# Kernel optimization log

Measured on AMD Instinct MI355X. Metric: run time of the kernel, lower is better.

## Reference

```python
"""Two consecutive layers of a hybrid parallel-head-group backbone for a diffusion / flow-matching generator over latent tokens.

Inputs:
  x      (BATCH, SEQ, D_MODEL)      noisy latent tokens (flattened GRID_W-wide latent grid)
  c      (BATCH, D_MODEL)           per-sample conditioning (timestep + pooled condition)
  ctx    (BATCH, CTX_LEN, D_MODEL)  context tokens, an un-noised prefix passing through the same layers
  c_ctx  (D_MODEL,)                 learned constant modulation vector for context tokens
  per-layer weights stacked over DEPTH (see setup_inputs)
Output:
  (BATCH, SEQ, D_MODEL) latent stream after DEPTH layers.

Each layer: adaLN modulation (shift, scale, gate) -> one combined input projection whose columns are
partitioned among three head groups [short gated conv | differential attention with 2-D axial rotary |
multi-scale pooling], each with its own SiLU gate path -> concatenation -> one output projection ->
DeepNorm post-LayerNorm residual x <- LN(alpha * x + gate * out).
"""
import math
import jax, jax.numpy as jnp
from jax import lax
import numpy as np

D_MODEL = 2048
BATCH = 4
SEQ = 4096
DEPTH = 2

GRID_W = 64
CTX_LEN = 256
D_MIX = D_MODEL
D_CONV = D_MIX // 4
D_ATTN = D_MIX // 2
D_POOL = D_MIX // 4
N_HEADS = 8
V_DIM = D_ATTN // N_HEADS
QK_DIM = V_DIM // 2
ATTN_SCALE = QK_DIM ** -0.5
Q_BLOCK = 128
CONV_W = 3
POOL_WINDOWS = (2, 4, 8, 16)
N_POOL_GROUPS = 4
POOL_GROUP = D_POOL // N_POOL_GROUPS
ROPE_THETA = 10000.0
LN_EPS = 1e-5
RMS_EPS = 1e-5
DEEPNORM_ALPHA = (2 * DEPTH) ** 0.25
DEEPNORM_BETA = (8 * DEPTH) ** -0.25
SPLIT_SIZES = (D_CONV, D_CONV, D_CONV, D_CONV, D_ATTN, D_ATTN, D_ATTN, D_ATTN, D_POOL, D_POOL)
SPLIT_POINTS = tuple(int(s) for s in np.cumsum(SPLIT_SIZES)[:-1])
D_IN = sum(SPLIT_SIZES)
ATT_K_OFF = 4 * D_CONV + D_ATTN
ATT_V_END = 4 * D_CONV + 3 * D_ATTN


def _layernorm(x, g, b):
    xf = x.astype(jnp.float32)
    mu = jnp.mean(xf, axis=-1, keepdims=True)
    var = jnp.mean(jnp.square(xf - mu), axis=-1, keepdims=True)
    return ((xf - mu) * lax.rsqrt(var + LN_EPS) * g + b).astype(x.dtype)


def _qk_heads(t):
    return t.reshape(t.shape[0], t.shape[1], N_HEADS, 2, QK_DIM)


def _v_heads(t):
    return t.reshape(t.shape[0], t.shape[1], N_HEADS, V_DIM)


def _rope_axial(x, rows, cols):
    half = QK_DIM // 2
    n = half // 2
    inv = ROPE_THETA ** (-jnp.arange(n, dtype=jnp.float32) / n)

    def rot(v, pos):
        ang = pos.astype(jnp.float32)[:, None] * inv
        cos = jnp.cos(ang)[None, :, None, None, :]
        sin = jnp.sin(ang)[None, :, None, None, :]
        v1, v2 = v[..., :n], v[..., n:]
        return jnp.concatenate([v1 * cos - v2 * sin, v1 * sin + v2 * cos], axis=-1)

    xf = x.astype(jnp.float32)
    return jnp.concatenate([rot(xf[..., :half], rows), rot(xf[..., half:], cols)], axis=-1).astype(x.dtype)


def _diff_attn(qb, k_all, v_all, lam):
    s = jnp.einsum('bqhid,bkhid->bhiqk', qb.astype(jnp.float32) * ATTN_SCALE, k_all.astype(jnp.float32))
    p = jax.nn.softmax(s, axis=-1)
    a = p[:, :, 0] - lam * p[:, :, 1]
    return jnp.einsum('bhqk,bkhe->bqhe', a.astype(v_all.dtype), v_all)


def _diff_subln(o, g, lam_init):
    of = o.astype(jnp.float32)
    y = of * lax.rsqrt(jnp.mean(jnp.square(of), axis=-1, keepdims=True) + RMS_EPS) * g * (1.0 - lam_init)
    return y.reshape(o.shape[0], o.shape[1], D_ATTN).astype(o.dtype)


def _short_conv(u, b_gate, c_gate, g, w):
    v = c_gate * u
    T = u.shape[1]
    vp = jnp.pad(v, ((0, 0), (1, 1), (0, 0)))
    y = vp[:, :T] * w[0] + vp[:, 1:T + 1] * w[1] + vp[:, 2:] * w[2]
    return jax.nn.silu(g) * (b_gate * y)


def _multiscale_pool(u, g, pool_w_l, pool_scale_l):
    B, T, _ = u.shape
    ug = u.reshape(B, T, N_POOL_GROUPS, POOL_GROUP).astype(jnp.float32)
    csum = jnp.concatenate([jnp.zeros_like(ug[:, :1]), jnp.cumsum(ug, axis=1)], axis=1)
    t = jnp.arange(T)
    diffs = []
    for gi, w in enumerate(POOL_WINDOWS):
        lo = jnp.clip(t - w // 2, 0, T)
        hi = jnp.clip(t + w - w // 2, 0, T)
        mean = (csum[:, hi, gi] - csum[:, lo, gi]) / (hi - lo).astype(jnp.float32)[None, :, None]
        diffs.append(mean - ug[:, :, gi])
    d = jnp.stack(diffs, axis=2).astype(u.dtype)
    y = jnp.einsum('btgc,gcd->btgd', d, pool_w_l).reshape(B, T, D_POOL) * pool_scale_l
    return jax.nn.silu(g) * y


def _mix_output(parts, att, lam_init, conv_w_l, subln_g_l, pool_w_l, pool_scale_l, w_out_l):
    cu, cb, cc, cg, _q, _k, _v, ag, pu, pg = parts
    y_conv = _short_conv(cu, cb, cc, cg, conv_w_l)
    y_attn = jax.nn.silu(ag) * _diff_subln(att, subln_g_l, lam_init)
    y_pool = _multiscale_pool(pu, pg, pool_w_l, pool_scale_l)
    return jnp.concatenate([y_conv, y_attn, y_pool], axis=-1) @ w_out_l


def setup_inputs(seed: int = 0) -> dict:
    key = jax.random.key(seed)
    ks = jax.random.split(key, 18)
    f32 = jnp.float32

    def nrm(k, shape, s):
        return s * jax.random.normal(k, shape, f32)

    return {
        'x': nrm(ks[0], (BATCH, SEQ, D_MODEL), 1.0),
        'c': nrm(ks[1], (BATCH, D_MODEL), 1.0),
        'ctx': nrm(ks[2], (BATCH, CTX_LEN, D_MODEL), 1.0),
        'c_ctx': nrm(ks[3], (D_MODEL,), 1.0),
        'w_mod': nrm(ks[4], (DEPTH, D_MODEL, 3 * D_MODEL), 0.5 * D_MODEL ** -0.5),
        'b_mod': nrm(ks[5], (DEPTH, 3 * D_MODEL), 0.02),
        'w_in': nrm(ks[6], (DEPTH, D_MODEL, D_IN), D_MODEL ** -0.5),
        'conv_w': nrm(ks[7], (DEPTH, CONV_W, D_CONV), CONV_W ** -0.5),
        'lam_q1': nrm(ks[8], (DEPTH, QK_DIM), 0.1),
        'lam_k1': nrm(ks[9], (DEPTH, QK_DIM), 0.1),
        'lam_q2': nrm(ks[10], (DEPTH, QK_DIM), 0.1),
        'lam_k2': nrm(ks[11], (DEPTH, QK_DIM), 0.1),
        'subln_g': 1.0 + nrm(ks[12], (DEPTH, V_DIM), 0.02),
        'pool_w': nrm(ks[13], (DEPTH, N_POOL_GROUPS, POOL_GROUP, POOL_GROUP), POOL_GROUP ** -0.5),
        'pool_scale': 1.0 + nrm(ks[14], (DEPTH, D_POOL), 0.02),
        'w_out': nrm(ks[15], (DEPTH, D_MIX, D_MODEL), DEEPNORM_BETA * D_MIX ** -0.5),
        'ln_g': 1.0 + nrm(ks[16], (DEPTH, D_MODEL), 0.02),
        'ln_b': nrm(ks[17], (DEPTH, D_MODEL), 0.02),
    }


def reference(x, c, ctx, c_ctx, w_mod, b_mod, w_in, conv_w, lam_q1, lam_k1, lam_q2, lam_k2,
              subln_g, pool_w, pool_scale, w_out, ln_g, ln_b):
    B, L, _ = x.shape
    ROWS = L // GRID_W
    rows = jnp.repeat(jnp.arange(ROWS, dtype=jnp.int32), GRID_W)
    cols = jnp.broadcast_to(jnp.arange(GRID_W, dtype=jnp.int32)[None, :], (ROWS, GRID_W)).reshape(-1)
    n_blk = L // Q_BLOCK
    xl, xc = x, ctx
    for l in range(DEPTH):
        last = l == DEPTH - 1
        sh_l, sc_l, g_l = jnp.split(jax.nn.silu(c) @ w_mod[l] + b_mod[l], 3, axis=-1)
        sh_c, sc_c, g_c = jnp.split(jax.nn.silu(c_ctx) @ w_mod[l] + b_mod[l], 3, axis=-1)
        hl = xl * (1.0 + sc_l[:, None, :]) + sh_l[:, None, :]
        hc = xc * (1.0 + sc_c) + sh_c
        lam_init = 0.8 - 0.6 * math.exp(-0.3 * l)
        lam = (jnp.exp(jnp.sum(lam_q1[l].astype(jnp.float32) * lam_k1[l].astype(jnp.float32)))
               - jnp.exp(jnp.sum(lam_q2[l].astype(jnp.float32) * lam_k2[l].astype(jnp.float32)))
               + lam_init)
        parts_l = jnp.split(hl @ w_in[l], SPLIT_POINTS, axis=-1)
        ql = _rope_axial(_qk_heads(parts_l[4]), rows, cols)
        kl = _rope_axial(_qk_heads(parts_l[5]), rows, cols)
        vl = _v_heads(parts_l[6])
        if last:
            kc, vc = jnp.split(hc @ w_in[l][:, ATT_K_OFF:ATT_V_END], 2, axis=-1)
            parts_c = None
        else:
            parts_c = jnp.split(hc @ w_in[l], SPLIT_POINTS, axis=-1)
            kc, vc = parts_c[5], parts_c[6]
        kc = _qk_heads(kc)
        vc = _v_heads(vc)
        k_all = jnp.concatenate([kc, kl], axis=1)
        v_all = jnp.concatenate([vc, vl], axis=1)
        q_blocks = ql.reshape(B, n_blk, Q_BLOCK, N_HEADS, 2, QK_DIM).swapaxes(0, 1)
        att_l = lax.map(lambda qb: _diff_attn(qb, k_all, v_all, lam), q_blocks)
        att_l = att_l.swapaxes(0, 1).reshape(B, L, N_HEADS, V_DIM)
        out_l = _mix_output(parts_l, att_l, lam_init, conv_w[l], subln_g[l], pool_w[l], pool_scale[l], w_out[l])
        xl_new = _layernorm(DEEPNORM_ALPHA * xl + g_l[:, None, :] * out_l, ln_g[l], ln_b[l])
        if not last:
            att_c = _diff_attn(_qk_heads(parts_c[4]), kc, vc, lam)
            out_c = _mix_output(parts_c, att_c, lam_init, conv_w[l], subln_g[l], pool_w[l], pool_scale[l], w_out[l])
            xc = _layernorm(DEEPNORM_ALPHA * xc + g_c * out_c, ln_g[l], ln_b[l])
        xl = xl_new
    return xl
```

## Files before the change

### kernel.hip

```cpp
#include <hip/hip_runtime.h>
#include <hip/hip_cooperative_groups.h>
#include <cstdio>
#include <cstdint>
namespace cg = cooperative_groups;
__device__ __forceinline__ int otid() { int t = threadIdx.x; asm volatile("" : "+v"(t)); return t; }
namespace pg8 {
#define PG8_LAS __attribute__((address_space(3)))
typedef unsigned short bf16_t;
typedef short bf16x8 __attribute__((ext_vector_type(8)));
typedef float f32x4 __attribute__((ext_vector_type(4)));
typedef unsigned u32x4 __attribute__((ext_vector_type(4)));
constexpr int BM = 256, BK = 64, HALF = 128, HTB = HALF * BK * 2  , STAGE_BYTES = 8 * HTB, NXCD = 8, WGM = 8;

__host__ __device__ __forceinline__ int lds_byte(int r, int c) { const int st = (r >> 4) * 2 + (c >> 5), rr = r & 15, cc = c & 31, ob = rr * 64 + cc * 2; return st * 1024 + (ob ^ (((ob >> 9) & 1) << 5)); }
__host__ __device__ __forceinline__ void stage_rc(int b, int& R, int& C) { const int st = b / 1024, sb = b % 1024, swz = sb ^ (((sb >> 9) & 1) << 5); R = (st >> 1) * 16 + swz / 64; C = (st & 1) * 32 + (swz % 64) / 2; }
__host__ __device__ __forceinline__ int perm32(int rho) { const int n = rho >> 4, i = rho & 15; return 8 * (i >> 2) + 4 * n + (i & 3); }

struct Unit { int pm, pn; };
struct Gemm { const bf16_t* A; const bf16_t* Bt; int M, N, K; };

struct StaticOrder {
    int nM, nN, nwg, G, c;
    __host__ __device__ void init(int M, int N, int G_, int c_) { nM = M / BM; nN = N / BM; nwg = nM * nN; G = G_; c = c_; }
    __host__ __device__ bool next(int i, Unit& u) const {
// ... 358 lines not shown
    { auto rr = __builtin_amdgcn_permlane32_swap(__float_as_uint(ps), __float_as_uint(ps), false, false);
      ps = __uint_as_float(rr[0]) + __uint_as_float(rr[1]); }
    float f = 1.f;
    if (__builtin_expect(__any(ps > 16777216.f), 0)) {
        if (ps > 16777216.f) { const int e = ((__float_as_uint(ps) >> 23) & 0xff) - 127; f = __uint_as_float((unsigned)(127 - e) << 23); mref += (float)e; }
#pragma unroll
        for (int r = 0; r < 16; ++r) { p0[r] *= f; p1[r] *= f; }
        ps *= f; l_reg *= f;
    }
    l_reg += ps;
#define PK4(P, BASE, OUT) do { unsigned a0 = cvtpk(P[BASE + 0], P[BASE + 1]), a1 = cvtpk(P[BASE + 2], P[BASE + 3]);   \
    unsigned b0 = cvtpk(P[BASE + 4], P[BASE + 5]), b1 = cvtpk(P[BASE + 6], P[BASE + 7]);                              \
    auto r0 = __builtin_amdgcn_permlane32_swap(a0, b0, false, false); auto r1 = __builtin_amdgcn_permlane32_swap(a1, b1, false, false); \
    u32x4 w = {r0[0], r1[0], r0[1], r1[1]}; OUT = *reinterpret_cast<bf16x8*>(&w); } while (0)
    PK4(p0, 0, pa0); PK4(p0, 8, pa1); PK4(p1, 0, pa2); PK4(p1, 8, pa3);
#undef PK4
    return f;
}
__device__ __forceinline__ void qkt(f32x16& p0, f32x16& p1, const LAS char* Ks, const bf16x8* qr, int r32, int hi) {
#pragma unroll
    for (int d0 = 0; d0 < 4; ++d0) { const int ch = d0 * 2 + hi;
        bf16x8 b0 = *(const LAS bf16x8*)(Ks + KSW(r32, ch));
        bf16x8 b1 = *(const LAS bf16x8*)(Ks + KSW(32 + r32, ch));
        if (d0 == 0) { p0 = __builtin_amdgcn_mfma_f32_32x32x16_bf16(b0, qr[0], f32x16{}, 0, 0, 0); p1 = __builtin_amdgcn_mfma_f32_32x32x16_bf16(b1, qr[0], f32x16{}, 0, 0, 0); }
        else { p0 = __builtin_amdgcn_mfma_f32_32x32x16_bf16(b0, qr[d0], p0, 0, 0, 0); p1 = __builtin_amdgcn_mfma_f32_32x32x16_bf16(b1, qr[d0], p1, 0, 0, 0); } }
}
__device__ __forceinline__ int v_st(int k, int c) { const int kk = (k & ~0xC) | ((k & 4) << 1) | ((k & 8) >> 1); return ((kk >> 3) * 4 + (c >> 5)) * 512 + ((kk & 7) * 32 + (c & 31)) * 2; }
__device__ __forceinline__ int v_rd_base(int lane) { return ((lane & 3) << 3) | (((lane >> 2) & 3) << 6) | (((lane >> 4) & 1) << 5) | (((lane >> 5) & 1) << 8); }
constexpr int v_rd_off(int d0, int ks, int half) { return d0 * 512 + ks * 4096 + half * 2048; }
template <int OFF> __device__ __forceinline__ s16x4 tr_read(int vb) {
    s16x4 r; asm volatile("ds_read_b64_tr_b16 %0, %1 offset:%2" : "=&v"(r) : "v"(vb), "i"(OFF) : "memory"); return r;
}
#define RD8(D0, X) const s16x4 X##0 = tr_read<v_rd_off(D0, 0, 0)>(vb), X##1 = tr_read<v_rd_off(D0, 0, 1)>(vb), X##2 = tr_read<v_rd_off(D0, 1, 0)>(vb), X##3 = tr_read<v_rd_off(D0, 1, 1)>(vb), \
    X##4 = tr_read<v_rd_off(D0, 2, 0)>(vb), X##5 = tr_read<v_rd_off(D0, 2, 1)>(vb), X##6 = tr_read<v_rd_off(D0, 3, 0)>(vb), X##7 = tr_read<v_rd_off(D0, 3, 1)>(vb)
#define WDEP(N, X) s16x4 X##w0 = X##0, X##w1 = X##1, X##w2 = X##2, X##w3 = X##3, X##w4 = X##4, X##w5 = X##5, X##w6 = X##6, X##w7 = X##7; \
    asm volatile("s_waitcnt lgkmcnt(" #N ")" : "+v"(X##w0), "+v"(X##w1), "+v"(X##w2), "+v"(X##w3), "+v"(X##w4), "+v"(X##w5), "+v"(X##w6), "+v"(X##w7) :: "memory")
#define PKV(L, H) (bf16x8){L[0], L[1], L[2], L[3], H[0], H[1], H[2], H[3]}
#define MM4(od, X) od = __builtin_amdgcn_mfma_f32_32x32x16_bf16(pa0, PKV(X##w0, X##w1), od, 0, 0, 0); od = __builtin_amdgcn_mfma_f32_32x32x16_bf16(pa1, PKV(X##w2, X##w3), od, 0, 0, 0); \
    od = __builtin_amdgcn_mfma_f32_32x32x16_bf16(pa2, PKV(X##w4, X##w5), od, 0, 0, 0); od = __builtin_amdgcn_mfma_f32_32x32x16_bf16(pa3, PKV(X##w6, X##w7), od, 0, 0, 0)
__device__ __forceinline__ void pv_d0(f32x16* o, int vb, bf16x8 pa0, bf16x8 pa1, bf16x8 pa2, bf16x8 pa3) {
    RD8(0, a);
    RD8(1, b); WDEP(8, a); MM4(o[0], a);
    RD8(2, c); WDEP(8, b); MM4(o[1], b);
    RD8(3, d); WDEP(8, c); MM4(o[2], c);
    WDEP(0, d); MM4(o[3], d);
}
#undef RD8
#undef WDEP
#undef PKV
#undef MM4

template <int VAR>
__device__ __forceinline__ void attn_map(const bf16_t* __restrict__ Qw, const bf16_t* __restrict__ Kc, const bf16_t* __restrict__ Vc, int ctx_row0, int lat_row0, int nct, int NT,
                                         LAS char* lds, f32x16 (&o)[4], float& l_out) {
    const int tid = otid(), wid = __builtin_amdgcn_readfirstlane(tid >> 6), lane = tid & 63, r32 = lane & 31, hi = lane >> 5;
    LAS char* V_lds = lds + LDS_V; LAS char* K_lds = lds + LDS_K;
    LAS float* ws = (LAS float*)(lds + LDS_WS) + wid * 64; LAS float* al_l = ws + 32;
    float m_reg = 0.f, l_reg = 0;
#pragma unroll
    for (int d = 0; d < 4; ++d) o[d] = f32x16{};
    const int krow = wid * 8 + (lane >> 3), kchunk = (lane & 7) ^ ((krow >> 1) & 7);
    const bf16_t* ksrc = Kc + (size_t)krow * DIN + kchunk * 8;
    const int kk = wid * 8 + ((lane & 31) >> 2), kkey = (kk & ~0xC) | ((kk & 4) << 1) | ((kk & 8) >> 1);
    const bf16_t* vsrc0 = Vc + (size_t)kkey * DIN + hi * 32 + (lane & 3) * 8;
    const int vb0 = (int)(uintptr_t)V_lds + v_rd_base(lane);
#define KROW(t) (((t) < nct) ? (ctx_row0 + (t) * 64) : (lat_row0 + ((t) - nct) * 64))
#define DMA(t, slot) do { const size_t ro_ = (size_t)KROW(t) * DIN; \
    __builtin_amdgcn_global_load_lds((const unsigned*)(ksrc + ro_), (LAS unsigned*)(K_lds + (slot) * SHM_K + wid * 1024), 16, 0, 0); \
    __builtin_amdgcn_global_load_lds((const unsigned*)(vsrc0 + ro_), (LAS unsigned*)(V_lds + (slot) * SHM_V + wid * 2048), 16, 0, 0); \
    __builtin_amdgcn_global_load_lds((const unsigned*)(vsrc0 + ro_ + 64), (LAS unsigned*)(V_lds + (slot) * SHM_V + wid * 2048 + 1024), 16, 0, 0); } while (0)
#define WAIT_BAR(N) asm volatile("s_waitcnt vmcnt(" #N ") lgkmcnt(0)\n\ts_barrier" ::: "memory")
#define RESC(a) do { if (__any((a) < 1.f)) { if (hi == 0) al_l[r32] = (a); asm volatile("s_waitcnt lgkmcnt(0)" ::: "memory"); \
    _Pragma("unroll") for (int d = 0; d < 4; ++d) _Pragma("unroll") for (int r = 0; r < 16; ++r) o[d][r] *= al_l[crow(r, hi)]; } } while (0)
#define STEP(C0, C1, alC, P0, P1, alP, t, GD) do { WAIT_BAR(0); \
    if (GD && !(VAR & 2)) { DMA((t) + 1, sn); } SBAR(); \
    qkt(C0, C1, K_lds + sc_ * SHM_K, qr, r32, hi); \
    { const float f_ = finishSM<VAR>(P0, P1, m_reg, l_reg, pa0, pa1, pa2, pa3); RESC(f_); } SBAR(); \
    if (!(VAR & 4)) pv_d0(o, vb0 + sp * SHM_V, pa0, pa1, pa2, pa3); partialSM<false, VAR>(C0, C1, m_reg); \
    sp = sc_; sc_ = sn; sn = (sn == NSLOT - 1) ? 0 : sn + 1; } while (0)
    f32x16 pA0, pA1, pB0, pB1; const float alA = 1.f, alB = 1.f; bf16x8 pa0, pa1, pa2, pa3; (void)alA; (void)alB;
    WAIT_BAR(0);
    bf16x8 qr[4];
#pragma unroll
    for (int d0 = 0; d0 < 4; ++d0) qr[d0] = *reinterpret_cast<const bf16x8*>(Qw + d0 * 16);
    if (!(VAR & 2)) { DMA(0, 0); DMA(1, 1); }
    WAIT_BAR(3);
    qkt(pA0, pA1, K_lds, qr, r32, hi); partialSM<true, VAR>(pA0, pA1, m_reg);
    int sp = 0, sc_ = 1, sn = 2;
    for (int j = 1; j + 1 < NT; j += 2) {
        STEP(pB0, pB1, alB, pA0, pA1, alA, j, true);
        STEP(pA0, pA1, alA, pB0, pB1, alB, j + 1, true);
    }
    STEP(pB0, pB1, alB, pA0, pA1, alA, NT - 1, false);
    { const float f_ = finishSM<VAR>(pB0, pB1, m_reg, l_reg, pa0, pa1, pa2, pa3); RESC(f_); } SBAR();
    pv_d0(o, vb0 + sp * SHM_V, pa0, pa1, pa2, pa3);
    l_out = l_reg;
#undef KROW
#undef DMA
#undef WAIT_BAR
#undef RESC
#undef STEP
}

constexpr int LDS_OB = 0, LDS_OA = 81920, LDS_ATT_END = LDS_OA + 65536;
static_assert(LDS_TOTAL <= LDS_OA, "attention LDS map");
template <int VAR = 0>
__device__ __forceinline__ void attn_unit(const Params& p, int l, int h, int qrow0, int ctx_row0, int lat_row0, int nct, int NT, float lam, float oml, LAS char* lds, bf16_t* Y) {
    const int tid = otid(), wid = tid >> 6, lane = tid & 63, r32 = lane & 31, hi = lane >> 5;
    const bf16_t* P = (const bf16_t*)(p.ws + OFF_P);
    LAS float* li_l = (LAS float*)(lds + LDS_WS) + wid * 64;
    f32x16 o[4]; float l_reg;
#ifndef MPN
#define MPN 2
#endif
#pragma unroll
    for (int mp = 0; mp < MPN; ++mp) {
        const bf16_t* Qw = P + (size_t)(qrow0 + wid * 32 + r32) * DIN + C_Q + h * 128 + mp * 64 + hi * 8;
        attn_map<VAR>(Qw, P + C_K + h * 128 + mp * 64, P + C_V + h * 128, ctx_row0, lat_row0, nct, NT, lds, o, l_reg);
        if (hi == 0) li_l[r32] = l_reg; asm volatile("s_waitcnt lgkmcnt(0)" ::: "memory");
        float rli[16];
#pragma unroll
        for (int r = 0; r < 16; ++r) rli[r] = __builtin_amdgcn_rcpf(li_l[crow(r, hi)]);
        if (mp == 1) __syncthreads();
        LAS bf16_t* ol = (LAS bf16_t*)(lds + (mp == 0 ? LDS_OA : LDS_OB)) + (wid * 32 + 4 * hi) * 128 + r32;
#pragma unroll
        for (int r = 0; r < 16; ++r)
#pragma unroll
            for (int d0 = 0; d0 < 4; ++d0) ol[((r & 3) + 8 * (r >> 2)) * 128 + d0 * 32] = (bf16_t)(cvtpk(o[d0][r] * rli[r], 0.f) & 0xffffu);
        if (mp == 1) {
            asm volatile("s_waitcnt lgkmcnt(0)" ::: "memory");
            int c4 = r32 * 4; asm volatile("" : "+v"(c4));
            const f32x4 g4 = *(const f32x4*)(p.subln_g + l * 128 + c4) * oml;
            const LAS bf16_t* A = (const LAS bf16_t*)(lds + LDS_OA) + (wid * 32 + hi) * 128 + c4;
            const LAS bf16_t* B = (const LAS bf16_t*)(lds + LDS_OB) + (wid * 32 + hi) * 128 + c4;
            const bf16_t* agp = P + (size_t)(qrow0 + wid * 32 + hi) * DIN + C_AG + h * 128 + c4;
            bf16_t* yp = Y + (size_t)(qrow0 + wid * 32 + hi) * DM + 512 + h * 128 + c4;
#pragma unroll 2
            for (int st = 0; st < 16; ++st) {
                const u32x2 av = *(const LAS u32x2*)(A + st * 256), bv = *(const LAS u32x2*)(B + st * 256);
                const u32x2 ag = *(const u32x2*)(agp + (size_t)(st * 2) * DIN);
                const float f0 = bflo(av.x) - lam * bflo(bv.x), f1 = bfhi(av.x) - lam * bfhi(bv.x), f2 = bflo(av.y) - lam * bflo(bv.y), f3 = bfhi(av.y) - lam * bfhi(bv.y);
                float ss = (f0 * f0 + f1 * f1) + (f2 * f2 + f3 * f3);
#pragma unroll
                for (int off = 1; off < 32; off <<= 1) ss += __shfl_xor(ss, off);
                const float rstd = __builtin_amdgcn_rsqf(ss * (1.f / 128.f) + RMS_EPS);
                const float y0 = f0 * rstd * g4[0] * silu_f(bflo(ag.x)), y1 = f1 * rstd * g4[1] * silu_f(bfhi(ag.x));
                const float y2 = f2 * rstd * g4[2] * silu_f(bflo(ag.y)), y3 = f3 * rstd * g4[3] * silu_f(bfhi(ag.y));
                u32x2 w; w.x = cvtpk(y0, y1); w.y = cvtpk(y2, y3);
                *(u32x2*)(yp + (size_t)(st * 2) * DM) = w;
            }
        }
    }
}
#undef KSW
#undef SBAR
}

__device__ __forceinline__ void seq_bounds(int R0, int& s0, int& s1) { if (R0 < NLAT) { s0 = R0 & ~(SEQ - 1); s1 = s0 + SEQ; } else { s0 = NLAT + ((R0 - NLAT) & ~(CTXL - 1)); s1 = s0 + CTXL; } }

__device__ __forceinline__ void unpack8(const u32x4 w, float (&f)[8]) { f[0] = bflo(w.x); f[1] = bfhi(w.x); f[2] = bflo(w.y); f[3] = bfhi(w.y); f[4] = bflo(w.z); f[5] = bfhi(w.z); f[6] = bflo(w.w); f[7] = bfhi(w.w); }

__device__ __forceinline__ void conv_item(const Params& p, int l, int rt) {
    const int tid = otid(), ch0 = (tid & 63) * 8, R0 = rt * 64, r0 = R0 + (tid >> 6) * 8; int s0, s1; seq_bounds(R0, s0, s1);
    const bf16_t* P = (const bf16_t*)(p.ws + OFF_P); bf16_t* Y = (bf16_t*)(p.ws + OFF_HY);
    const float* cw = p.conv_w + l * 3 * 512 + ch0;
    float w0[8], w1[8], w2[8];
#pragma unroll
    for (int j = 0; j < 8; ++j) { w0[j] = cw[j]; w1[j] = cw[512 + j]; w2[j] = cw[1024 + j]; }
#define LD16(row, sect) (*(const u32x4*)(P + (size_t)(row) * DIN + (sect) * 512 + ch0))
    float vp[8], vc[8], vn[8], a[8], b[8];
#pragma unroll
    for (int j = 0; j < 8; ++j) vp[j] = 0.f;
    if (r0 - 1 >= s0) { unpack8(LD16(r0 - 1, 0), a); unpack8(LD16(r0 - 1, 2), b);
#pragma unroll
        for (int j = 0; j < 8; ++j) vp[j] = a[j] * b[j]; }
    { unpack8(LD16(r0, 0), a); unpack8(LD16(r0, 2), b);
#pragma unroll
      for (int j = 0; j < 8; ++j) vc[j] = a[j] * b[j]; }
#pragma unroll 2
    for (int i = 0; i < 8; ++i) { const int row = r0 + i;
#pragma unroll
        for (int j = 0; j < 8; ++j) vn[j] = 0.f;
        if (row + 1 < s1) { unpack8(LD16(row + 1, 0), a); unpack8(LD16(row + 1, 2), b);
#pragma unroll
            for (int j = 0; j < 8; ++j) vn[j] = a[j] * b[j]; }
        unpack8(LD16(row, 1), a); unpack8(LD16(row, 3), b);
        float y[8];
#pragma unroll
        for (int j = 0; j < 8; ++j) y[j] = silu_f(b[j]) * a[j] * (w0[j] * vp[j] + w1[j] * vc[j] + w2[j] * vn[j]);
        u32x4 w; w.x = pk2(y[0], y[1]); w.y = pk2(y[2], y[3]); w.z = pk2(y[4], y[5]); w.w = pk2(y[6], y[7]);
        *(u32x4*)(Y + (size_t)row * DM + ch0) = w;
#pragma unroll
        for (int j = 0; j < 8; ++j) { vp[j] = vc[j]; vc[j] = vn[j]; } }
#undef LD16
}

__device__ __forceinline__ void pool_item(const Params& p, int l, int rt, int g, LAS unsigned char* lds) {
    const int tid = otid(), R0 = rt * 64; int s0, s1; seq_bounds(R0, s0, s1);
    const bf16_t* P = (const bf16_t*)(p.ws + OFF_P); bf16_t* Y = (bf16_t*)(p.ws + OFF_HY);
    LAS bf16_t* ut = (LAS bf16_t*)lds;
    LAS bf16_t* dt = ut + 80 * 136;
    for (int c = tid; c < 1280; c += NTHREADS) { const int row = c >> 4, ch = c & 15, grow = R0 - 8 + row;
        u32x4 v = (u32x4){0u, 0u, 0u, 0u}; if (grow >= s0 && grow < s1) v = *(const u32x4*)(P + (size_t)grow * DIN + C_PU + g * 128 + ch * 8);
        *(LAS u32x4*)(ut + row * 136 + ch * 8) = v; }
    __syncthreads();
    { const int cp = tid & 63, rg = tid >> 6, hw = 1 << g, t0 = R0 + rg * 8;
#define LDU(lrow) (*(const LAS unsigned*)(ut + (lrow) * 136 + 2 * cp))
      float a0 = 0.f, a1 = 0.f;
      for (int j = -hw; j < hw; ++j) { const unsigned u = LDU(rg * 8 + 8 + j); a0 += bflo(u); a1 += bfhi(u); }
#pragma unroll
      for (int i = 0; i < 8; ++i) { const int t = t0 + i, lr = rg * 8 + 8 + i; const int lo_t = (t - hw < s0) ? s0 : t - hw, hi_t = (t + hw > s1) ? s1 : t + hw;
          const float inv = 1.f / (float)(hi_t - lo_t); const unsigned u = LDU(lr);
          *(LAS unsigned*)(dt + (rg * 8 + i) * 136 + 2 * cp) = pk2(a0 * inv - bflo(u), a1 * inv - bfhi(u));
          const unsigned un = LDU(lr + hw), uo = LDU(lr - hw);
          a0 += bflo(un) - bflo(uo); a1 += bfhi(un) - bfhi(uo); }
#undef LDU
    }
    __syncthreads();
    { const int wid = tid >> 6, lane = tid & 63, mt = wid & 3, nh = wid >> 2, fr = lane & 15, fq = lane >> 4;
      const bf16_t* PWT = (const bf16_t*)(p.ws + OFF_PWT) + (size_t)(l * 4 + g) * 128 * 128;
      f32x4 acc[4];
#pragma unroll
      for (int n = 0; n < 4; ++n) acc[n] = (f32x4){0.f, 0.f, 0.f, 0.f};
#pragma unroll
      for (int ks = 0; ks < 4; ++ks) { const bf16x8 a = *(const LAS bf16x8*)(dt + (mt * 16 + fr) * 136 + ks * 32 + fq * 8);
#pragma unroll
          for (int n = 0; n < 4; ++n) { const bf16x8 b = *(const bf16x8*)(PWT + (size_t)(nh * 64 + n * 16 + fr) * 128 + ks * 32 + fq * 8);
              acc[n] = __builtin_amdgcn_mfma_f32_16x16x32_bf16(a, b, acc[n], 0, 0, 0); } }
#pragma unroll
      for (int n = 0; n < 4; ++n)
#pragma unroll
          for (int j = 0; j < 4; ++j) { const int row = R0 + mt * 16 + 4 * fq + j, col = g * 128 + nh * 64 + n * 16 + fr;
              const float pg = bf2f(P[(size_t)row * DIN + C_PG + col]);
              const float y = silu_f(pg) * p.pool_scale[l * 512 + col] * acc[n][j];
              Y[(size_t)row * DM + 1536 + col] = (bf16_t)(pk2(y, 0.f) & 0xffffu); } }
    __syncthreads();
}

__device__ __forceinline__ void phase_mix(const Params& p, int l, LAS unsigned char* lds) {
    const int G = gridDim.x, blk = blockIdx.x, lane = otid() & 63;
    const float lam_init = (l == 0) ? 0.2f : 0.35550906759096935f;
    float lam;
    { const float a = p.lq1[l * 64 + lane] * p.lk1[l * 64 + lane], b = p.lq2[l * 64 + lane] * p.lk2[l * 64 + lane];
      lam = __expf(wave_sum(a)) - __expf(wave_sum(b)) + lam_init; }
    const int nrt = (l == 0) ? MROWS / 64 : NLAT / 64;
    const int n_conv = nrt, n_pool = nrt * 4, n_cattn = (l == 0) ? 32 : 0;
#ifndef NO_CONV
    for (int it = blk; it < n_conv; it += G) conv_item(p, l, it);
#endif
#ifndef NO_POOL
    for (int it = blk; it < n_pool; it += G) pool_item(p, l, it >> 2, it & 3, lds);
#endif
#ifdef PROBE_CP2
    for (int it = blk; it < n_conv; it += G) conv_item(p, l, it);
    for (int it = blk; it < n_pool; it += G) pool_item(p, l, it >> 2, it & 3, lds);
#endif
#ifndef NO_LATTN
    for (int u = blk; u < 512 + n_cattn; u += G) {
        int h, qrow0, crow0, lrow0, NT;
        if (u < 512) {
            int bh, qb;
            if (G == 256) { const int i = u >> 8, xcd = blk & 7, j = blk >> 3; bh = xcd * 4 + i * 2 + (j >> 4); qb = j & 15; }
            else { bh = u >> 4; qb = u & 15; }
            const int b = bh >> 3; h = bh & 7; qrow0 = b * SEQ + qb * 256; crow0 = NLAT + b * CTXL; lrow0 = b * SEQ; NT = 68;
        } else { const int q = u - 512, b = q >> 3; h = q & 7; qrow0 = NLAT + b * CTXL; crow0 = qrow0; lrow0 = qrow0; NT = 4; }
        att::attn_unit<0>(p, l, h, qrow0, crow0, lrow0, 4, NT, lam, 1.f - lam_init, (LAS char*)lds, (bf16_t*)(p.ws + OFF_HY));
    }
#endif
#ifdef PROBE_ATT
    if (l == 0) for (int u = blk; u < 512; u += G) {
        int bh, qb; if (G == 256) { const int i = u >> 8, xcd = blk & 7, j = blk >> 3; bh = xcd * 4 + i * 2 + (j >> 4); qb = j & 15; } else { bh = u >> 4; qb = u & 15; }
        const int b = bh >> 3, h = bh & 7;
        att::attn_unit<PROBE_ATT - 1>(p, l, h, b * SEQ + qb * 256, NLAT + b * CTXL, b * SEQ, 4, 68, lam, 1.f - lam_init, (LAS char*)lds, (bf16_t*)(p.ws + WS_END));
    }
#endif
    __syncthreads();
}

__device__ __forceinline__ void phase_ln(const Params& p, int l, bool final) {
    const int G = gridDim.x, tid = otid(), wid = tid >> 6, lane = tid & 63;
    const int nrows = final ? NLAT : MROWS;
    const float* MODF = (const float*)(p.ws + OFF_MODF); bf16_t* H = (bf16_t*)(p.ws + OFF_HY);
    const float* lg = p.ln_g + l * DM; const float* lb = p.ln_b + l * DM;
    for (int row = blockIdx.x * 8 + wid; row < nrows; row += G * 8) {
        const bool lat = row < NLAT;
        float* src = lat ? p.out + (size_t)row * DM : (float*)(p.ws + OFF_ZC) + (size_t)(row - NLAT) * DM;
        f32x4 v[8]; float s = 0.f;
#pragma unroll
        for (int i = 0; i < 8; ++i) { v[i] = *(const f32x4*)(src + (i * 64 + lane) * 4); s += (v[i][0] + v[i][1]) + (v[i][2] + v[i][3]); }
        const float mean = wave_sum(s) * (1.f / DM); float q = 0.f;
#pragma unroll
        for (int i = 0; i < 8; ++i) { const f32x4 d = v[i] - mean; q += (d[0] * d[0] + d[1] * d[1]) + (d[2] * d[2] + d[3] * d[3]); }
        const float rstd = __builtin_amdgcn_rsqf(wave_sum(q) * (1.f / DM) + LN_EPS);
        const int b = lat ? (row >> 12) : 4;
#pragma unroll
        for (int i = 0; i < 8; ++i) { const int col = (i * 64 + lane) * 4;
            const f32x4 xn = (v[i] - mean) * rstd * *(const f32x4*)(lg + col) + *(const f32x4*)(lb + col);
            if (lat) *(f32x4*)(src + col) = xn;
            if (!final) { const f32x4 sh = *(const f32x4*)(MODF + (size_t)(5 + b) * 6144 + col), sc = *(const f32x4*)(MODF + (size_t)(5 + b) * 6144 + 2048 + col);
                const f32x4 h = xn * (sc + 1.f) + sh; u32x2 w; w.x = pk2(h[0], h[1]); w.y = pk2(h[2], h[3]); *(u32x2*)(H + (size_t)row * DM + col) = w; } }
    }
}

__global__ void __launch_bounds__(NTHREADS, 2) hybrid_fwd(Params p) {
    extern __shared__ __attribute__((aligned(16))) unsigned char lds_g[];
    LAS unsigned char* lds = (LAS unsigned char*)lds_g;
    cg::grid_group grid = cg::this_grid();
    const int G = gridDim.x;

#ifndef PH_MASK
#define PH_MASK 0xFF
#endif
    if constexpr (PH_MASK & 1) phase0(p, lds);
    grid.sync();
    if constexpr (PH_MASK & 2) phase_mod0(p);
    grid.sync();
#pragma unroll 1
    for (int l = 0; l < 2; ++l) {
        if constexpr (PH_MASK & 4) {
            pg8::Gemm g{(const bf16_t*)(p.ws + OFF_HY), (const bf16_t*)(p.ws + OFF_WTIN) + (size_t)l * DIN * DM, (l == 0) ? MROWS : NLAT, DIN, DM};
            OrderX S; S.base.init((l == 0) ? MROWS : NLAT, DIN, G, (int)blockIdx.x); S.nextra = (l == 0) ? 0 : 32; S.epm0 = 64; S.epn0 = 12; S.epnn = 8;
            EpiIn E{(bf16_t*)(p.ws + OFF_P), (const float*)(p.ws + OFF_ROPE)};
            pg8::gemm_phase<EpiIn, OrderX, true, true>(lds, g, S, E);
        }
        grid.sync();
        if constexpr (PH_MASK & 8) phase_mix(p, l, lds);
#ifdef PROBE_MIX2
        grid.sync(); phase_mix(p, l, lds);
#endif
        grid.sync();
        if constexpr (PH_MASK & 16) {
            pg8::Gemm g{(const bf16_t*)(p.ws + OFF_HY), (const bf16_t*)(p.ws + OFF_WTOUT) + (size_t)l * DM * DM, (l == 0) ? MROWS : NLAT, DM, DM};
            OrderX S; S.base.init((l == 0) ? MROWS : NLAT, DM, G, (int)blockIdx.x); S.nextra = 0; S.epm0 = 0; S.epn0 = 0; S.epnn = 1;
            EpiOut E{(l == 0) ? p.x : p.out, p.ctx, p.out, (float*)(p.ws + OFF_ZC), (const float*)(p.ws + OFF_MODF) + (size_t)l * 5 * 6144 + 4096};
            pg8::gemm_phase<EpiOut, OrderX, true, true>(lds, g, S, E);
        }
        grid.sync();
        if constexpr (PH_MASK & 32) phase_ln(p, l, l == 1);
        if (l == 0) grid.sync();
    }
}

extern "C" void kernel_launch(void* const* d_in, const int* in_sizes, int n_in, void* d_out, int out_size, void* d_ws, size_t ws_size, hipStream_t stream) {
    static int grid_blocks = 0;
    if (grid_blocks == 0) {
        if (n_in != 18 || in_sizes[0] != NLAT * DM || out_size != NLAT * DM || ws_size < WS_END) {
            fprintf(stderr, "kernel_launch: shape/workspace mismatch: n_in %d in0 %d out %d ws %zu (need %zu)\n", n_in, n_in > 0 ? in_sizes[0] : -1, out_size, ws_size, (size_t)WS_END); grid_blocks = -1; return; }
        int dev = 0, cus = 0, per_cu = 0;
        hipGetDevice(&dev); hipDeviceGetAttribute(&cus, hipDeviceAttributeMultiprocessorCount, dev);
        if (hipFuncSetAttribute((const void*)hybrid_fwd, hipFuncAttributeMaxDynamicSharedMemorySize, LDS_BYTES) != hipSuccess) { fprintf(stderr, "kernel_launch: hipFuncSetAttribute failed\n"); grid_blocks = -1; return; }
        if (hipOccupancyMaxActiveBlocksPerMultiprocessor(&per_cu, (const void*)hybrid_fwd, NTHREADS, LDS_BYTES) != hipSuccess || per_cu < 1) { fprintf(stderr, "kernel_launch: occupancy query gave %d\n", per_cu); per_cu = 1; }
        (void)hipGetLastError();
        grid_blocks = cus * 1;
        if (grid_blocks > 256) grid_blocks = 256;
    }
    if (grid_blocks < 0) return;
    Params p{};
    p.x = (const float*)d_in[0]; p.c = (const float*)d_in[1]; p.ctx = (const float*)d_in[2]; p.c_ctx = (const float*)d_in[3]; p.w_mod = (const float*)d_in[4]; p.b_mod = (const float*)d_in[5];
    p.w_in = (const float*)d_in[6]; p.conv_w = (const float*)d_in[7]; p.lq1 = (const float*)d_in[8]; p.lk1 = (const float*)d_in[9]; p.lq2 = (const float*)d_in[10]; p.lk2 = (const float*)d_in[11];
    p.subln_g = (const float*)d_in[12]; p.pool_w = (const float*)d_in[13]; p.pool_scale = (const float*)d_in[14]; p.w_out = (const float*)d_in[15]; p.ln_g = (const float*)d_in[16]; p.ln_b = (const float*)d_in[17];
    p.out = (float*)d_out; p.ws = (unsigned char*)d_ws;
    void* args[] = {&p};
    const hipError_t e = hipLaunchCooperativeKernel((const void*)hybrid_fwd, dim3(grid_blocks), dim3(NTHREADS), args, LDS_BYTES, stream);
    if (e != hipSuccess) fprintf(stderr, "kernel_launch: cooperative launch failed: %s (grid %d)\n", hipGetErrorString(e), grid_blocks);
}
```

Before: 2.872 ms.

## Replace cooperative grid.sync with hierarchical per-XCD atomic barrier

Replaces most grid-wide cooperative syncs with a custom two-level barrier: blocks first arrive on a counter for their XCD, then one leader per XCD arrives on a top-level counter, and the release is fanned back out through per-XCD generation words. The aim is to cut the cost of cross-die atomic traffic during each of the roughly ten grid barriers. It adds a memset of the first 16 KB of workspace before every launch, spin loops with a timeout escape, and a dependence on reading the XCC id from a hardware register. That first 16 KB region may overlap other workspace data.

```diff
diff --git a/kernel.hip b/kernel.hip
--- a/kernel.hip
+++ b/kernel.hip
@@ -684,10 +684,82 @@
     }
 }
 
+#define XB_TMO      128
+#define XB_XCNT(j)  (256  + 64 * (j))
+#define XB_XSUB(j)  (1280 + 64 * (j))
+#define XB_XGEN(j)  (2304 + 64 * (j))
+#define XB_TOP      3328
+#define XB_TOPGEN   3392
+#define XCD_BAR_WORDS 3456
+#define XB_SPIN_CAP (1u << 18)
+
+__device__ __forceinline__ unsigned xb_ld(unsigned* p)              { return __hip_atomic_load(p, __ATOMIC_RELAXED, __HIP_MEMORY_SCOPE_AGENT); }
+__device__ __forceinline__ unsigned xb_add(unsigned* p, unsigned v) { return __hip_atomic_fetch_add(p, v, __ATOMIC_RELAXED, __HIP_MEMORY_SCOPE_AGENT); }
+__device__ __forceinline__ unsigned xb_xcc_id() { return (unsigned)__builtin_amdgcn_s_getreg((3 << 11) | 20) & 0xFu; }
+#define XB_SPIN(cond, bar) do { unsigned _sp = 0; while (cond) { __builtin_amdgcn_s_sleep(1); \
+    if ((++_sp & 255u) == 0u) { if (xb_ld(&(bar)[XB_TMO])) break; if (_sp > XB_SPIN_CAP) { atomicAdd(&(bar)[XB_TMO], 1u); break; } } } } while (0)
+
+struct XcdBarrier {
+    unsigned* bar; unsigned x;
+    volatile LAS unsigned* st;
+};
+
+__device__ __forceinline__ XcdBarrier xcd_barrier_post(unsigned* bar, volatile LAS unsigned* st) {
+    XcdBarrier b; b.bar = bar; b.x = xb_xcc_id(); b.st = st;
+    if (threadIdx.x == 0) (void)xb_add(&bar[XB_XCNT(b.x)], 1u);
+    return b;
+}
+__device__ __forceinline__ void xcd_barrier_complete(unsigned* bar, unsigned x, unsigned& nloc, unsigned& nx) {
+    const unsigned G = gridDim.x * gridDim.y * gridDim.z;
+    unsigned sum, cnt, mine, sp = 0u;
+    for (;;) {
+        sum = 0u; cnt = 0u; mine = 0u;
+#pragma unroll
+        for (unsigned j = 0; j < 16; ++j) { const unsigned c = xb_ld(&bar[XB_XCNT(j)]); sum += c; cnt += (c > 0u) ? 1u : 0u; mine = (j == x) ? c : mine; }
+        if (sum == G) break;
+        __builtin_amdgcn_s_sleep(1);
+        if ((++sp & 255u) == 0u) { if (xb_ld(&bar[XB_TMO])) break; if (sp > XB_SPIN_CAP) { atomicAdd(&bar[XB_TMO], 1u); break; } }
+    }
+    nloc = mine > 0u ? mine : 1u; nx = cnt > 0u ? cnt : 1u;
+}
+
+__device__ __forceinline__ void xcd_barrier(const XcdBarrier& b) {
+    asm volatile("s_waitcnt vmcnt(0)" ::: "memory");
+    __syncthreads();
+    if (threadIdx.x == 0) {
+        unsigned* bar = b.bar;
+        __builtin_amdgcn_s_waitcnt(0);
+        unsigned nloc = b.st[0], nx = b.st[1];
+        if (nloc == 0u) { xcd_barrier_complete(bar, b.x, nloc, nx); b.st[0] = nloc; b.st[1] = nx; }
+        const unsigned old = xb_add(&bar[XB_XSUB(b.x)], 1u);
+        const unsigned gen = old / nloc;
+        if (old + 1u == (gen + 1u) * nloc) {
+            __builtin_amdgcn_fence(__ATOMIC_RELEASE, "agent");
+            asm volatile("s_waitcnt vmcnt(0)" ::: "memory");
+            const unsigned og = xb_add(&bar[XB_TOP], 1u);
+            const unsigned tg = og / nx;
+            if (og + 1u == (tg + 1u) * nx) xb_add(&bar[XB_TOPGEN], 1u);
+            else XB_SPIN(xb_ld(&bar[XB_TOPGEN]) == tg, bar);
+            __builtin_amdgcn_fence(__ATOMIC_ACQUIRE, "agent");
+            xb_add(&bar[XB_XGEN(b.x)], 1u);
+            asm volatile("s_waitcnt vmcnt(0)" ::: "memory");
+        } else {
+            XB_SPIN(xb_ld(&bar[XB_XGEN(b.x)]) == gen, bar);
+            __builtin_amdgcn_fence(__ATOMIC_ACQUIRE, "agent");
+            asm volatile("s_waitcnt vmcnt(0)" ::: "memory");
+        }
+    }
+    __syncthreads();
+}
+
 __global__ void __launch_bounds__(NTHREADS, 2) hybrid_fwd(Params p) {
     extern __shared__ __attribute__((aligned(16))) unsigned char lds_g[];
     LAS unsigned char* lds = (LAS unsigned char*)lds_g;
     cg::grid_group grid = cg::this_grid();
+    { volatile LAS unsigned* st0 = (volatile LAS unsigned*)(lds + 147456 + 64); if (threadIdx.x < 2) st0[threadIdx.x] = 0u; }
+    __syncthreads();
+    XcdBarrier xbar = xcd_barrier_post((unsigned*)p.ws, (volatile LAS unsigned*)(lds + 147456 + 64));
+#define GSYNC() xcd_barrier(xbar)
     const int G = gridDim.x;
 
 #ifndef PH_MASK
@@ -696,7 +768,7 @@
     if constexpr (PH_MASK & 1) phase0(p, lds);
     grid.sync();
     if constexpr (PH_MASK & 2) phase_mod0(p);
-    grid.sync();
+    GSYNC();
 #pragma unroll 1
     for (int l = 0; l < 2; ++l) {
         if constexpr (PH_MASK & 4) {
@@ -705,21 +777,21 @@
             EpiIn E{(bf16_t*)(p.ws + OFF_P), (const float*)(p.ws + OFF_ROPE)};
             pg8::gemm_phase<EpiIn, OrderX, true, true>(lds, g, S, E);
         }
-        grid.sync();
+        GSYNC();
         if constexpr (PH_MASK & 8) phase_mix(p, l, lds);
 #ifdef PROBE_MIX2
-        grid.sync(); phase_mix(p, l, lds);
+        GSYNC(); phase_mix(p, l, lds);
 #endif
-        grid.sync();
+        GSYNC();
         if constexpr (PH_MASK & 16) {
             pg8::Gemm g{(const bf16_t*)(p.ws + OFF_HY), (const bf16_t*)(p.ws + OFF_WTOUT) + (size_t)l * DM * DM, (l == 0) ? MROWS : NLAT, DM, DM};
             OrderX S; S.base.init((l == 0) ? MROWS : NLAT, DM, G, (int)blockIdx.x); S.nextra = 0; S.epm0 = 0; S.epn0 = 0; S.epnn = 1;
             EpiOut E{(l == 0) ? p.x : p.out, p.ctx, p.out, (float*)(p.ws + OFF_ZC), (const float*)(p.ws + OFF_MODF) + (size_t)l * 5 * 6144 + 4096};
             pg8::gemm_phase<EpiOut, OrderX, true, true>(lds, g, S, E);
         }
-        grid.sync();
+        GSYNC();
         if constexpr (PH_MASK & 32) phase_ln(p, l, l == 1);
-        if (l == 0) grid.sync();
+        if (l == 0) GSYNC();
     }
 }
 
@@ -742,6 +814,7 @@
     p.w_in = (const float*)d_in[6]; p.conv_w = (const float*)d_in[7]; p.lq1 = (const float*)d_in[8]; p.lk1 = (const float*)d_in[9]; p.lq2 = (const float*)d_in[10]; p.lk2 = (const float*)d_in[11];
     p.subln_g = (const float*)d_in[12]; p.pool_w = (const float*)d_in[13]; p.pool_scale = (const float*)d_in[14]; p.w_out = (const float*)d_in[15]; p.ln_g = (const float*)d_in[16]; p.ln_b = (const float*)d_in[17];
     p.out = (float*)d_out; p.ws = (unsigned char*)d_ws;
+    if (hipMemsetAsync(d_ws, 0, 16384, stream) != hipSuccess) { fprintf(stderr, "kernel_launch: hipMemsetAsync failed\n"); return; }
     void* args[] = {&p};
     const hipError_t e = hipLaunchCooperativeKernel((const void*)hybrid_fwd, dim3(grid_blocks), dim3(NTHREADS), args, LDS_BYTES, stream);
     if (e != hipSuccess) fprintf(stderr, "kernel_launch: cooperative launch failed: %s (grid %d)\n", hipGetErrorString(e), grid_blocks);
```

Result: faster. 2.731 ms (-4.9%).
